# Optimization experiments

Hardware: AMD Instinct MI355X
Metric: run time of the kernel (lower is better)

## Reference

```python
"""Hybrid decoder trunk: 2 post-norm (DeepNorm) layers, each with parallel head groups.

Every layer runs a Hymba-style parallel token mixer. One combined input projection
produces all columns for two head groups:
  - FoX forgetting-attention group (8 heads x 64): causal softmax attention whose logits
    carry the cumulative data-dependent bias sum_{s<j<=t} log f_j, swept over 128-query blocks.
  - HGRN2 group (4 heads, key/state expansion 128, value dim 128): gated linear recurrence
    S_t = diag(f_t) S_{t-1} + (1-f_t)^T i_t, o_t = S_t^T q_t, with a learned per-layer lower
    bound on f and an RMSNorm + swish output gate, evaluated chunkwise.
Group outputs are concatenated and passed through one output projection. The channel mixer
is a gated MLP with a causal depthwise width-3 convolution between the up-projection and the
activation. Residuals use DeepNorm: x <- LayerNorm(alpha*x + sublayer(x)).

Inputs: x (BATCH, SEQ, D_MODEL) float32 plus per-layer stacked parameters.
Output: (BATCH, SEQ, D_MODEL).
"""
import jax, jax.numpy as jnp
from jax import lax

D_MODEL = 1024
BATCH = 4
SEQ = 8192
DEPTH = 2

N_ATTN_HEADS = 8
ATTN_HEAD_DIM = 64
ATTN_WIDTH = N_ATTN_HEADS * ATTN_HEAD_DIM
N_REC_HEADS = 4
REC_HEAD_DIM = 128
REC_WIDTH = N_REC_HEADS * REC_HEAD_DIM
D_MIX = ATTN_WIDTH + REC_WIDTH
IN_COLS = 3 * ATTN_WIDTH + N_ATTN_HEADS + 4 * REC_WIDTH
SPLIT_POINTS = (ATTN_WIDTH, 2 * ATTN_WIDTH, 3 * ATTN_WIDTH,
                3 * ATTN_WIDTH + N_ATTN_HEADS,
                3 * ATTN_WIDTH + N_ATTN_HEADS + REC_WIDTH,
                3 * ATTN_WIDTH + N_ATTN_HEADS + 2 * REC_WIDTH,
                3 * ATTN_WIDTH + N_ATTN_HEADS + 3 * REC_WIDTH)
D_FF = 2816
CONV_WIDTH = 3
FOX_BLOCK = 128
HGRN_CHUNK = 64
LN_EPS = 1e-5
RMS_EPS = 1e-6
DEEPNORM_ALPHA = (2.0 * DEPTH) ** 0.25
DEEPNORM_BETA = (8.0 * DEPTH) ** -0.25


def _layer_norm(x, g, b):
    xf = x.astype(jnp.float32)
    mu = jnp.mean(xf, axis=-1, keepdims=True)
    var = jnp.mean(jnp.square(xf - mu), axis=-1, keepdims=True)
    y = (xf - mu) * lax.rsqrt(var + LN_EPS)
    return (y * g.astype(jnp.float32) + b.astype(jnp.float32)).astype(x.dtype)


def _rms_norm_heads(x, g):
    xf = x.astype(jnp.float32)
    y = xf * lax.rsqrt(jnp.mean(jnp.square(xf), axis=-1, keepdims=True) + RMS_EPS)
    return y * g.astype(jnp.float32)


def _fox_attention(q, k, v, logf):
    B, H, S, D = q.shape
    n_blocks = S // FOX_BLOCK
    c = jnp.cumsum(logf.astype(jnp.float32), axis=-1)
    qf = q.astype(jnp.float32) * (D ** -0.5)
    kf = k.astype(jnp.float32)
    vf = v.astype(jnp.float32)
    q_blocks = qf.reshape(B, H, n_blocks, FOX_BLOCK, D).transpose(2, 0, 1, 3, 4)
    c_blocks = c.reshape(B, H, n_blocks, FOX_BLOCK).transpose(2, 0, 1, 3)
    key_pos = jnp.arange(S)

    def block(args):
        q_i, c_i, i = args
        s = jnp.einsum('bhqd,bhkd->bhqk', q_i, kf) + c_i[..., :, None] - c[..., None, :]
        q_pos = i * FOX_BLOCK + jnp.arange(FOX_BLOCK)
        s = jnp.where(key_pos[None, :] <= q_pos[:, None], s, -jnp.inf)
        p = jax.nn.softmax(s, axis=-1)
        return jnp.einsum('bhqk,bhkd->bhqd', p, vf)

    o = lax.map(block, (q_blocks, c_blocks, jnp.arange(n_blocks)))
    return o.transpose(1, 2, 0, 3, 4).reshape(B, H, S, D)


def _hgrn2_chunked(q, k, v, logf):
    B, H, S, DK = q.shape
    DV = v.shape[-1]
    C = HGRN_CHUNK
    n_chunks = S // C

    def to_chunks(t):
        return t.astype(jnp.float32).reshape(B, H, n_chunks, C, t.shape[-1]).transpose(2, 0, 1, 3, 4)

    qc, kc, vc, gc = to_chunks(q), to_chunks(k), to_chunks(v), to_chunks(logf)
    b = jnp.cumsum(gc, axis=-2)
    causal = jnp.tril(jnp.ones((C, C), dtype=bool))

    def step(state, inp):
        q_i, k_i, v_i, b_i = inp
        diff = b_i[..., :, None, :] - b_i[..., None, :, :]
        decay = jnp.where(causal[:, :, None], jnp.exp(jnp.minimum(diff, 0.0)), 0.0)
        scores = jnp.einsum('bhtd,bhsd,bhtsd->bhts', q_i, k_i, decay)
        o = jnp.einsum('bhts,bhse->bhte', scores, v_i) \
            + jnp.einsum('bhtd,bhde->bhte', q_i * jnp.exp(b_i), state)
        b_last = b_i[..., -1:, :]
        state = jnp.exp(b_last[..., 0, :])[..., None] * state \
            + jnp.einsum('bhsd,bhse->bhde', k_i * jnp.exp(b_last - b_i), v_i)
        return state, o

    state0 = jnp.zeros((B, H, DK, DV), jnp.float32)
    _, o = lax.scan(step, state0, (qc, kc, vc, b))
    return o.transpose(1, 2, 0, 3, 4).reshape(B, H, S, DV)


def _causal_depthwise_conv(h, w, bias):
    S = h.shape[1]
    hp = jnp.pad(h, ((0, 0), (CONV_WIDTH - 1, 0), (0, 0)))
    y = bias
    for j in range(CONV_WIDTH):
        y = y + w[j] * hp[:, j:j + S, :]
    return y


def setup_inputs(seed: int = 0) -> dict:
    key = jax.random.key(seed)
    ks = jax.random.split(key, 17)

    def nrm(k, shape, scale):
        return jax.random.normal(k, shape, jnp.float32) * scale

    col_scale = jnp.concatenate([
        jnp.ones((2 * ATTN_WIDTH,), jnp.float32),
        jnp.full((ATTN_WIDTH,), DEEPNORM_BETA, jnp.float32),
        jnp.ones((N_ATTN_HEADS + 2 * REC_WIDTH,), jnp.float32),
        jnp.full((REC_WIDTH,), DEEPNORM_BETA, jnp.float32),
        jnp.ones((REC_WIDTH,), jnp.float32)])

    return {
        'x': nrm(ks[0], (BATCH, SEQ, D_MODEL), 1.0),
        'ln_emb_g': 1.0 + nrm(ks[1], (D_MODEL,), 0.05),
        'ln_emb_b': nrm(ks[2], (D_MODEL,), 0.02),
        'w_in': nrm(ks[3], (DEPTH, D_MODEL, IN_COLS), D_MODEL ** -0.5) * col_scale,
        'fox_f_bias': 1.0 + nrm(ks[4], (DEPTH, N_ATTN_HEADS), 0.1),
        'fox_norm_g': 1.0 + nrm(ks[5], (DEPTH, ATTN_WIDTH), 0.05),
        'hgrn_lower_bounds': nrm(ks[6], (DEPTH, REC_WIDTH), 0.1),
        'hgrn_norm_g': 1.0 + nrm(ks[7], (DEPTH, REC_WIDTH), 0.05),
        'w_o': nrm(ks[8], (DEPTH, D_MIX, D_MODEL), D_MIX ** -0.5 * DEEPNORM_BETA),
        'ln_mix_g': 1.0 + nrm(ks[9], (DEPTH, D_MODEL), 0.05),
        'ln_mix_b': nrm(ks[10], (DEPTH, D_MODEL), 0.02),
        'w_up': nrm(ks[11], (DEPTH, D_MODEL, 2 * D_FF), D_MODEL ** -0.5 * DEEPNORM_BETA),
        'conv_w': nrm(ks[12], (DEPTH, CONV_WIDTH, 2 * D_FF), CONV_WIDTH ** -0.5),
        'conv_b': nrm(ks[13], (DEPTH, 2 * D_FF), 0.02),
        'w_down': nrm(ks[14], (DEPTH, D_FF, D_MODEL), D_FF ** -0.5 * DEEPNORM_BETA),
        'ln_ffn_g': 1.0 + nrm(ks[15], (DEPTH, D_MODEL), 0.05),
        'ln_ffn_b': nrm(ks[16], (DEPTH, D_MODEL), 0.02),
    }


def reference(x, ln_emb_g, ln_emb_b, w_in, fox_f_bias, fox_norm_g, hgrn_lower_bounds,
              hgrn_norm_g, w_o, ln_mix_g, ln_mix_b, w_up, conv_w, conv_b, w_down,
              ln_ffn_g, ln_ffn_b):
    B, S, _ = x.shape
    dtype = x.dtype

    lb_sm = jax.nn.softmax(hgrn_lower_bounds.astype(jnp.float32), axis=0)
    lb_cum = jnp.cumsum(lb_sm, axis=0)
    lower_bounds = lb_cum - lb_cum[0:1]

    def heads(t, n_heads):
        return t.reshape(B, S, n_heads, -1).transpose(0, 2, 1, 3)

    x = _layer_norm(x, ln_emb_g, ln_emb_b)

    for l in range(DEPTH):
        proj = x @ w_in[l]
        q_a, k_a, v_a, f_a, q_r, f_r, i_r, g_r = jnp.split(proj, SPLIT_POINTS, axis=-1)

        logf_a = jax.nn.log_sigmoid((f_a + fox_f_bias[l]).astype(jnp.float32)).transpose(0, 2, 1)
        o_a = _fox_attention(heads(q_a, N_ATTN_HEADS), heads(k_a, N_ATTN_HEADS),
                             heads(v_a, N_ATTN_HEADS), logf_a)
        o_a = _rms_norm_heads(o_a.transpose(0, 2, 1, 3),
                              fox_norm_g[l].reshape(N_ATTN_HEADS, ATTN_HEAD_DIM))
        o_a = o_a.reshape(B, S, ATTN_WIDTH)

        lb = lower_bounds[l]
        logf_r = jnp.logaddexp(jnp.log(lb),
                               jnp.log1p(-lb) + jax.nn.log_sigmoid(f_r.astype(jnp.float32)))
        k_r = -jnp.expm1(logf_r)
        o_r = _hgrn2_chunked(heads(jax.nn.silu(q_r), N_REC_HEADS), heads(k_r, N_REC_HEADS),
                             heads(i_r, N_REC_HEADS), heads(logf_r, N_REC_HEADS))
        o_r = _rms_norm_heads(o_r.transpose(0, 2, 1, 3),
                              hgrn_norm_g[l].reshape(N_REC_HEADS, REC_HEAD_DIM))
        o_r = o_r.reshape(B, S, REC_WIDTH) * jax.nn.silu(g_r.astype(jnp.float32))

        mix = jnp.concatenate([o_a, o_r], axis=-1).astype(dtype) @ w_o[l]
        x = _layer_norm(DEEPNORM_ALPHA * x + mix, ln_mix_g[l], ln_mix_b[l])

        h = _causal_depthwise_conv(x @ w_up[l], conv_w[l], conv_b[l])
        a, u = jnp.split(h, 2, axis=-1)
        ffn = (jax.nn.gelu(a, approximate=False) * u) @ w_down[l]
        x = _layer_norm(DEEPNORM_ALPHA * x + ffn, ln_ffn_g[l], ln_ffn_b[l])

    return x
```

## Files before the change

kernel.hip:

```cpp
#include <hip/hip_runtime.h>
#include <hip/hip_cooperative_groups.h>
#include <hip/hip_bf16.h>
#include <cstdio>
#include <cstdint>
#include <cmath>
namespace pg8 {
#define PG8_LAS __attribute__((address_space(3)))
typedef unsigned short bf16_t;
typedef short bf16x8 __attribute__((ext_vector_type(8)));
typedef float f32x4 __attribute__((ext_vector_type(4)));
typedef unsigned u32x4 __attribute__((ext_vector_type(4)));
constexpr int BM = 256, BK = 64, HALF = 128, HTB = HALF * BK * 2  , STAGE_BYTES = 8 * HTB, NXCD = 8, WGM = 4;

__host__ __device__ __forceinline__ int lds_byte(int r, int c) { const int st = (r >> 4) * 2 + (c >> 5), rr = r & 15, cc = c & 31, ob = rr * 64 + cc * 2; return st * 1024 + (ob ^ (((ob >> 9) & 1) << 5)); }
__host__ __device__ __forceinline__ void stage_rc(int b, int& R, int& C) { const int st = b / 1024, sb = b % 1024, swz = sb ^ (((sb >> 9) & 1) << 5); R = (st >> 1) * 16 + swz / 64; C = (st & 1) * 32 + (swz % 64) / 2; }
__host__ __device__ __forceinline__ int perm32(int rho) { const int n = rho >> 4, i = rho & 15; return 8 * (i >> 2) + 4 * n + (i & 3); }

struct Unit { int pm, pn; };
struct Gemm { const bf16_t* A; const bf16_t* Bt; int M, N, K; };

struct StaticOrder {
    int nM, nN, nwg, G, c;
    __host__ __device__ void init(int M, int N, int G_, int c_) { nM = M / BM; nN = N / BM; nwg = nM * nN; G = G_; c = c_; }
    __host__ __device__ bool next(int i, Unit& u) const {
// ... 611 lines not shown
    asm volatile("s_waitcnt vmcnt(0)" ::: "memory");
    __syncthreads();
    if (threadIdx.x == 0) {
        unsigned* bar = b.bar; unsigned xq = b.x; asm volatile("" : "+s"(bar), "+s"(xq));
        __builtin_amdgcn_s_waitcnt(0);
        unsigned nloc = b.st[0], nx = b.st[1];
        if (nloc == 0u) { xcd_barrier_complete(bar, xq, nloc, nx); b.st[0] = nloc; b.st[1] = nx; }
        const unsigned old = xb_add(&bar[XB_XSUB(xq)], 1u);
        const unsigned gen = old / nloc;
        if (old + 1u == (gen + 1u) * nloc) {
            __builtin_amdgcn_fence(__ATOMIC_RELEASE, "agent");
            asm volatile("s_waitcnt vmcnt(0)" ::: "memory");
            const unsigned og = xb_add(&bar[XB_TOP], 1u);
            const unsigned tg = og / nx;
            if (og + 1u == (tg + 1u) * nx) xb_add(&bar[XB_TOPGEN], 1u);
            else XB_SPIN(xb_ld(&bar[XB_TOPGEN]) == tg, bar);
            __builtin_amdgcn_fence(__ATOMIC_ACQUIRE, "agent");
            xb_add(&bar[XB_XGEN(xq)], 1u);
            asm volatile("s_waitcnt vmcnt(0)" ::: "memory");
        } else {
            XB_SPIN(xb_ld(&bar[XB_XGEN(xq)]) == gen, bar);
            __builtin_amdgcn_fence(__ATOMIC_ACQUIRE, "agent");
            asm volatile("s_waitcnt vmcnt(0)" ::: "memory");
        }
    }
    __syncthreads();
}

struct Ptrs {
    const float *x, *ln_emb_g, *ln_emb_b, *w_in, *fox_f_bias, *fox_norm_g, *hlb, *hgrn_norm_g, *w_o, *ln_mix_g, *ln_mix_b, *w_up, *conv_w, *conv_b, *w_down, *ln_ffn_g, *ln_ffn_b;
    float* out; unsigned char* ws;
};

__device__ __forceinline__ void prologue_weights(const Ptrs& P, LAS unsigned char* lds, int gw, int NGW, int wave, int lane, int gtid, int nthr) {
    LAS float* scr = (LAS float*)(lds + wave * 16384);
    bf16* win = (bf16*)(P.ws + WS_WIN); bf16* wo = (bf16*)(P.ws + WS_WO); bf16* wup = (bf16*)(P.ws + WS_WUP); bf16* wdn = (bf16*)(P.ws + WS_WDN);
    constexpr int IT0 = 16 * 48, IT1 = 16 * 64, IT2 = 16 * 32, IT3 = 44 * 16 * 4, IT7 = 44 * 32;
    constexpr int PER_LAYER = IT0 + IT1 + IT2 + IT3 + IT7;
    for (int it = gw; it < 2 * PER_LAYER; it += NGW) {
        const int l = it / PER_LAYER; int r = it % PER_LAYER;
        const float* wi = P.w_in + (size_t)l * 1024 * INC; const float* wu = P.w_up + (size_t)l * 1024 * 2 * DFF;
        bf16* winl = win + (size_t)l * NPROJ * 1024; bf16* wupl = wup + (size_t)l * 2 * DFF * 1024;
        if (r < IT0) { p0_transpose_item(wi, INC, 1024, 1536, winl, 0, scr, r, lane); continue; } r -= IT0;
        if (r < IT1) { p0_transpose_item(wi + 1544, INC, 1024, 2048, winl, 1536, scr, r, lane); continue; } r -= IT1;
        if (r < IT2) { p0_transpose_item(P.w_o + (size_t)l * 1024 * 1024, 1024, 1024, 1024, wo + (size_t)l * 1024 * 1024, 0, scr, r, lane); continue; } r -= IT2;
        if (r < IT3) { const int sgm = r >> 6, ri = r & 63; p0_transpose_item(wu + ((sgm & 1) ? DFF : 0) + (sgm >> 1) * 128, 2 * DFF, 1024, 128, wupl, sgm * 128, scr, ri, lane); continue; } r -= IT3;
        p0_transpose_item(P.w_down + (size_t)l * DFF * 1024, 1024, DFF, 1024, wdn + (size_t)l * 1024 * DFF, 0, scr, r, lane);
    }
    float* wfa = (float*)(P.ws + WS_WFA);
    for (int i = gtid; i < 2 * 8 * 1024; i += nthr) { const int l = i >> 13, j = (i >> 10) & 7, k = i & 1023; wfa[i] = P.w_in[(size_t)l * 1024 * INC + (size_t)k * INC + 1536 + j]; }
}


template <int LN_NR, bool FA> __device__ __forceinline__ void ln_phase(const float* xsrc, const bf16* xsrcb, const bf16* add, float alpha, float* xdst, bf16* XN, const float* g, const float* bta, const float* wfa, int wfa_ld, const float* fbias, float* lfa,
                                         LAS float* wl, int gw, int NGW, int lane, int tid) {
    if (FA && wfa_ld == 0) { for (int i = tid; i < 8 * 1024 / 4; i += NWAVES * 64) ((LAS f32x4*)wl)[i] = ((const f32x4*)wfa)[i]; __syncthreads(); }
    else if (FA) {
        for (int k = tid; k < 1024; k += NWAVES * 64) { const f32x4 a = *(const f32x4*)(wfa + (size_t)k * wfa_ld), b = *(const f32x4*)(wfa + (size_t)k * wfa_ld + 4);
            wl[k] = a.x; wl[1024 + k] = a.y; wl[2048 + k] = a.z; wl[3072 + k] = a.w; wl[4096 + k] = b.x; wl[5120 + k] = b.y; wl[6144 + k] = b.z; wl[7168 + k] = b.w; }
        __syncthreads(); }
    f32x4 gv[4], bv[4];
#pragma unroll
    for (int j = 0; j < 4; ++j) { gv[j] = ((const f32x4*)g)[lane + 64 * j]; bv[j] = ((const f32x4*)bta)[lane + 64 * j]; }
    const float fb = (FA && lane < 8) ? fbias[lane] : 0.f;
#pragma nounroll
    for (int m0 = gw; m0 < M; m0 += LN_NR * NGW) {
        f32x4 v[LN_NR][4]; unsigned long long av[LN_NR][4];
#pragma unroll
        for (int r = 0; r < LN_NR; ++r) { const int m = m0 + r * NGW;
            if (xsrc) { const GAS f32x4* xr = (const GAS f32x4*)(xsrc + (size_t)m * D) + lane;
#pragma unroll
                for (int j = 0; j < 4; ++j) v[r][j] = xr[64 * j]; }
            else { const GAS unsigned long long* xr = (const GAS unsigned long long*)(xsrcb + (size_t)m * D) + lane;
#pragma unroll
                for (int j = 0; j < 4; ++j) { const unsigned long long a = xr[64 * j]; const unsigned lo = (unsigned)a, hi = (unsigned)(a >> 32);
                    v[r][j] = (f32x4){__uint_as_float(lo << 16), __uint_as_float(lo & 0xffff0000u), __uint_as_float(hi << 16), __uint_as_float(hi & 0xffff0000u)}; } }
            if (add) { const GAS unsigned long long* ar = (const GAS unsigned long long*)(add + (size_t)m * D) + lane;
#pragma unroll
                for (int j = 0; j < 4; ++j) av[r][j] = ar[64 * j]; } }
#pragma unroll
        for (int r = 0; r < LN_NR; ++r) { const int m = m0 + r * NGW; float s = 0.f;
            if (add) {
#pragma unroll
                for (int j = 0; j < 4; ++j) { const unsigned lo = (unsigned)av[r][j], hi = (unsigned)(av[r][j] >> 32);
                    v[r][j] = v[r][j] * alpha + (f32x4){__uint_as_float(lo << 16), __uint_as_float(lo & 0xffff0000u), __uint_as_float(hi << 16), __uint_as_float(hi & 0xffff0000u)}; } }
#pragma unroll
            for (int j = 0; j < 4; ++j) s += (v[r][j].x + v[r][j].y) + (v[r][j].z + v[r][j].w);
            const float mean = wave_sum(s) * (1.f / D); float s2 = 0.f;
#pragma unroll
            for (int j = 0; j < 4; ++j) { v[r][j] = v[r][j] - mean; s2 += (v[r][j].x * v[r][j].x + v[r][j].y * v[r][j].y) + (v[r][j].z * v[r][j].z + v[r][j].w * v[r][j].w); }
            const float rstd = 1.f / sqrtf(wave_sum(s2) * (1.f / D) + LN_EPS);
#pragma unroll
            for (int j = 0; j < 4; ++j) v[r][j] = (v[r][j] * rstd) * gv[j] + bv[j];
            if (XN) { GAS unsigned long long* o8 = (GAS unsigned long long*)(XN + (size_t)m * D) + lane;
#pragma unroll
                for (int j = 0; j < 4; ++j) o8[64 * j] = (unsigned long long)pk2(v[r][j].x, v[r][j].y) | ((unsigned long long)pk2(v[r][j].z, v[r][j].w) << 32); }
            if (xdst) { GAS f32x4* o = (GAS f32x4*)(xdst + (size_t)m * D) + lane;
#pragma unroll
                for (int j = 0; j < 4; ++j) o[64 * j] = v[r][j]; }
            if (FA) { float mine = 0.f;
#pragma unroll
                for (int h = 0; h < 8; ++h) { float d = 0.f;
#pragma unroll
                    for (int j = 0; j < 4; ++j) { const f32x4 w = ((const LAS f32x4*)wl)[h * 256 + lane + 64 * j]; d += (v[r][j].x * w.x + v[r][j].y * w.y) + (v[r][j].z * w.z + v[r][j].w * w.w); }
                    d = wave_sum(d); if (lane == h) mine = d; }
                if (lane < 8) { const float z = mine + fb; lfa[(size_t)m * 8 + lane] = fminf(z, 0.f) - __logf(1.0f + __expf(-fabsf(z))); } } }
    }
}

__device__ __forceinline__ void cumsum_phase(const float* lfa, float* c2, int b, LAS float* scr, int tid, int wave, int lane) {
    const f32x4* src = (const f32x4*)(lfa + ((size_t)b * SEQ + 16 * tid) * 8);
    float a[16][8];
#pragma unroll
    for (int i = 0; i < 16; ++i) { const f32x4 p = src[2 * i], q = src[2 * i + 1]; a[i][0] = p.x; a[i][1] = p.y; a[i][2] = p.z; a[i][3] = p.w; a[i][4] = q.x; a[i][5] = q.y; a[i][6] = q.z; a[i][7] = q.w; }
#pragma unroll
    for (int i = 1; i < 16; ++i)
#pragma unroll
        for (int h = 0; h < 8; ++h) a[i][h] += a[i - 1][h];
    float off[8];
#pragma unroll
    for (int h = 0; h < 8; ++h) { float t = a[15][h], inc = t;
#pragma unroll
        for (int o = 1; o < 64; o <<= 1) { const float u = __shfl_up(inc, o); if (lane >= o) inc += u; }
        off[h] = inc - t; if (lane == 63) scr[wave * 8 + h] = inc; }
    __syncthreads();
#pragma unroll
    for (int h = 0; h < 8; ++h) { float p = 0.f; for (int w = 0; w < wave; ++w) p += scr[w * 8 + h]; off[h] += p; }
#pragma unroll
    for (int h = 0; h < 8; ++h) { f32x4* dst = (f32x4*)(c2 + ((size_t)(b * 8 + h)) * SEQ + 16 * tid);
#pragma unroll
        for (int i4 = 0; i4 < 4; ++i4) dst[i4] = (f32x4){(a[4 * i4][h] + off[h]) * LOG2E, (a[4 * i4 + 1][h] + off[h]) * LOG2E, (a[4 * i4 + 2][h] + off[h]) * LOG2E, (a[4 * i4 + 3][h] + off[h]) * LOG2E}; }
    __syncthreads();
}

#ifndef THR_EXTRA
#define THR_EXTRA 0.0f
#endif
__device__ __forceinline__ void fox_norms(const bf16* QA, const bf16* KA, unsigned* kmax, unsigned* qmax, int gw, int lane) {
    if (gw >= M / 16) return;
    float kq = 0.f, qq = 0.f;
#pragma unroll 4
    for (int i = 0; i < 16; ++i) { const size_t off = ((size_t)(16 * gw + i)) * 512 + lane * 8;
        const v4u kv = *(const v4u*)(KA + off), qv = *(const v4u*)(QA + off); float sk = 0.f, sq = 0.f;
#pragma unroll
        for (int j = 0; j < 4; ++j) { const float k0 = __uint_as_float(kv[j] << 16), k1 = __uint_as_float(kv[j] & 0xffff0000u), q0 = __uint_as_float(qv[j] << 16), q1 = __uint_as_float(qv[j] & 0xffff0000u); sk += k0 * k0 + k1 * k1; sq += q0 * q0 + q1 * q1; }
        sk += __shfl_xor(sk, 1); sk += __shfl_xor(sk, 2); sk += __shfl_xor(sk, 4); sq += __shfl_xor(sq, 1); sq += __shfl_xor(sq, 2); sq += __shfl_xor(sq, 4);
        kq = fmaxf(kq, sk); qq = fmaxf(qq, sq); }
    if ((lane & 7) == 0) { const int row0 = 16 * gw, b = row0 / SEQ, qb = (row0 % SEQ) / 256, h = lane >> 3;
        atomicMax(kmax + b * 8 + h, __float_as_uint(kq)); atomicMax(qmax + (b * 8 + h) * 32 + qb, __float_as_uint(qq)); }
}
__device__ __forceinline__ void fox_tstart(const float* c2, const unsigned* kmax, const unsigned* qmax, unsigned* tsout, int u) {
    if (u >= 1024) return;
    const int bh = u & 31, qb = u >> 5, q0 = qb * 256;
    const float kn = sqrtf(__uint_as_float(kmax[bh])) * 1.01f, qn = sqrtf(__uint_as_float(qmax[bh * 32 + qb])) * 1.01f;
    const float* cb = c2 + (size_t)bh * SEQ; const float thr = -152.0f - qn * kn - THR_EXTRA;
    const float cq0 = cb[q0];
    int T = q0 / 64 - 1;
// ... 75 lines not shown
          for (int jj = 0; jj < 2; ++jj) { const int sb = 2 * (w & 1) + jj; f32x4 p = (f32x4){0.f, 0.f, 0.f, 0.f};
              if (sb <= tb) {
#pragma unroll
                  for (int kk = 0; kk < 4; ++kk) { const bf16x8 A = *(const LAS bf16x8*)(QT + (16 * tb + n16) * QT_P + (32 * kk + 8 * g) * 2), B = *(const LAS bf16x8*)(KT + (16 * sb + n16) * QT_P + (32 * kk + 8 * g) * 2); p = MFMA16(A, B, p); }
                  if (sb == tb) {
#pragma unroll
                      for (int i = 0; i < 4; ++i) if (n16 > 4 * g + i) p[i] = 0.f; } }
#pragma unroll
              for (int i = 0; i < 4; ++i) *(LAS unsigned short*)(PB + (16 * tb + 4 * g + i) * KH_P + (16 * sb + n16) * 2) = (unsigned short)f2bf(p[i]); } }
        __syncthreads();
        bf16x8 vB[2];
#pragma unroll
        for (int kk = 0; kk < 2; ++kk) vB[kk] = *(const LAS bf16x8*)(VT + (16 * w + n16) * KH_P + (32 * kk + 8 * g) * 2);
#pragma unroll
        for (int mt = 0; mt < 4; ++mt) { f32x4 acc = (f32x4){0.f, 0.f, 0.f, 0.f};
#pragma unroll
            for (int kk = 0; kk < 2; ++kk) { const bf16x8 A = *(const LAS bf16x8*)(PB + (16 * mt + n16) * KH_P + (32 * kk + 8 * g) * 2); acc = MFMA16(A, vB[kk], acc); }
            *(unsigned long long*)(OI + (((size_t)it * 8 + w) * 4 + mt) * 256 + lane * 4) = (unsigned long long)cvtpk(acc[0], acc[1]) | ((unsigned long long)cvtpk(acc[2], acc[3]) << 32); }
#pragma unroll
        for (int j = 0; j < 8; ++j) { f32x4 acc = (f32x4){0.f, 0.f, 0.f, 0.f};
#pragma unroll
            for (int kk = 0; kk < 2; ++kk) { const bf16x8 A = *(const LAS bf16x8*)(KH + (16 * j + n16) * KH_P + (32 * kk + 8 * g) * 2); acc = MFMA16(A, vB[kk], acc); }
            { const int bh_ = it >> 7; const size_t T0_ = (size_t)(bh_ >> 2) * SEQ + 64 * (it & 127);
              *(unsigned long long*)((bf16*)(LF + (T0_ + 8 * w + j) * 512 + (bh_ & 3) * 128) + lane * 4) = (unsigned long long)cvtpk(acc[0], acc[1]) | ((unsigned long long)cvtpk(acc[2], acc[3]) << 32); } }
    }
    __syncthreads();
}
typedef unsigned u32x2 __attribute__((ext_vector_type(2)));
__device__ __forceinline__ f32x4 up4(u32x2 v) { return (f32x4){__uint_as_float(v.x << 16), __uint_as_float(v.x & 0xffff0000u), __uint_as_float(v.y << 16), __uint_as_float(v.y & 0xffff0000u)}; }
__device__ __forceinline__ void hgrn_scan(int task, float* LF, const float* DLg, int lane) {
    if (task >= 16 * 64) return;
    const int bh = task >> 6, wj = task & 63, g = lane >> 4;
    bf16* up = (bf16*)(LF + ((size_t)(bh >> 2) * SEQ + wj) * 512 + (bh & 3) * 128) + lane * 4;
    const float* dlp = DLg + (size_t)bh * 128 * 128 + 16 * (wj & 7) + 4 * g;
    f32x4 S = (f32x4){0.f, 0.f, 0.f, 0.f};
    u32x2 ub[8]; f32x4 db[8];
#pragma unroll
    for (int k = 0; k < 8; ++k) { ub[k] = *(const u32x2*)(up + (size_t)k * 65536); db[k] = *(const f32x4*)(dlp + (size_t)k * 128); }
#pragma nounroll
    for (int c0 = 0; c0 < SEQ / 64; c0 += 8) {
        u32x2 un[8]; f32x4 dn[8];
        if (c0 + 8 < SEQ / 64) {
#pragma unroll
            for (int k = 0; k < 8; ++k) { un[k] = *(const u32x2*)(up + (size_t)(c0 + 8 + k) * 65536); dn[k] = *(const f32x4*)(dlp + (size_t)(c0 + 8 + k) * 128); } }
        else {
#pragma unroll
            for (int k = 0; k < 8; ++k) { un[k] = (u32x2){0u, 0u}; dn[k] = (f32x4){0.f, 0.f, 0.f, 0.f}; } }
#pragma unroll
        for (int k = 0; k < 8; ++k) { *(u32x2*)(up + (size_t)(c0 + k) * 65536) = (u32x2){cvtpk(S[0], S[1]), cvtpk(S[2], S[3])}; S = S * db[k] + up4(ub[k]); }
#pragma unroll
        for (int k = 0; k < 8; ++k) { ub[k] = un[k]; db[k] = dn[k]; }
    }
}
__device__ __forceinline__ void hgrn_out_phase(int first, int stride, const float* LF, const bf16* QS, const bf16* OI, const bf16* GQ, const float* gnorm, bf16* MIX, LAS unsigned char* lds) {
    int tid_ = threadIdx.x; asm volatile("" : "+v"(tid_)); const int tid = tid_, lane = tid & 63, w = __builtin_amdgcn_readfirstlane(tid >> 6), n16 = lane & 15, g = lane >> 4;
    if (first >= NITEMS) return;
    LAS float* RS = (LAS float*)(lds + O_RS);
    bf16x8 qf[4][4]; u32x2 oif[4], sp[8]; unsigned short gq[16];
#define HO_LOAD(IT) do { const int bh_ = (IT) >> 7, hc_ = (bh_ & 3) * 128; const size_t T0_ = (size_t)(bh_ >> 2) * SEQ + 64 * ((IT) & 127); \
      _Pragma("unroll") for (int mt = 0; mt < 4; ++mt) { _Pragma("unroll") for (int kk = 0; kk < 4; ++kk) qf[mt][kk] = *(const bf16x8*)(QS + (size_t)(IT) * 8192 + (16 * mt + n16) * 128 + 32 * kk + 8 * g); \
          oif[mt] = *(const u32x2*)(OI + (((size_t)(IT) * 8 + w) * 4 + mt) * 256 + lane * 4); \
          _Pragma("unroll") for (int i = 0; i < 4; ++i) gq[4 * mt + i] = GQ[(T0_ + 16 * mt + 4 * g + i) * 512 + hc_ + 16 * w + n16]; } \
      _Pragma("unroll") for (int j = 0; j < 8; ++j) sp[j] = *(const u32x2*)((const bf16*)(LF + (T0_ + 8 * w + j) * 512 + hc_) + lane * 4); } while (0)
    HO_LOAD(first);
    int par = 0;
    for (int it = first; it < NITEMS; it += stride, par ^= 1) {
        const int bh = it >> 7, hc = (bh & 3) * 128; const size_t T0 = (size_t)(bh >> 2) * SEQ + 64 * (it & 127);
        const float gn = gnorm[hc + 16 * w + n16];
        f32x4 o[4], gf[4];
#pragma unroll
        for (int mt = 0; mt < 4; ++mt) { f32x4 acc = up4(oif[mt]); gf[mt] = (f32x4){bf2f(gq[4 * mt]), bf2f(gq[4 * mt + 1]), bf2f(gq[4 * mt + 2]), bf2f(gq[4 * mt + 3])};
#pragma unroll
            for (int kk = 0; kk < 4; ++kk) acc = MFMA16(qf[mt][kk], __builtin_bit_cast(bf16x8, (v4u){sp[2 * kk].x, sp[2 * kk].y, sp[2 * kk + 1].x, sp[2 * kk + 1].y}), acc);
            o[mt] = acc; }
        asm volatile("" ::: "memory");
        if (it + stride < NITEMS) HO_LOAD(it + stride);
        LAS float* RSc = RS + par * 512;
#pragma unroll
        for (int mt = 0; mt < 4; ++mt) { f32x4 q = o[mt] * o[mt];
#pragma unroll
            for (int sh = 1; sh < 16; sh <<= 1) { q[0] += __shfl_xor(q[0], sh); q[1] += __shfl_xor(q[1], sh); q[2] += __shfl_xor(q[2], sh); q[3] += __shfl_xor(q[3], sh); }
            if (n16 == 0) *(LAS f32x4*)(RSc + w * 64 + 16 * mt + 4 * g) = q; }
        asm volatile("s_waitcnt lgkmcnt(0)\n\ts_barrier" ::: "memory");
#pragma unroll
        for (int mt = 0; mt < 4; ++mt) { f32x4 tot = (f32x4){0.f, 0.f, 0.f, 0.f};
#pragma unroll
            for (int ww = 0; ww < 8; ++ww) tot += *(const LAS f32x4*)(RSc + ww * 64 + 16 * mt + 4 * g);
#pragma unroll
            for (int i = 0; i < 4; ++i) { const float r = __builtin_amdgcn_rsqf(tot[i] * (1.f / 128.f) + RMS_EPS); const float val = o[mt][i] * r * gn * gf[mt][i];
                MIX[(T0 + 16 * mt + 4 * g + i) * 1024 + 512 + hc + 16 * w + n16] = (unsigned short)f2bf(val); } }
    }
    __syncthreads();
#undef HO_LOAD
}
}
namespace cg = cooperative_groups;
#ifndef PHM
#define PHM 0xffff
#endif
#define PH(b) if constexpr ((PHM >> (b)) & 1)
#ifndef DUPP
#define DUPP 0
#endif
#define GSYNC() do { xcd_barrier(xbar); if (DUPP == 9) xcd_barrier(xbar); } while (0)
#ifndef PG8_SP2_
#define PG8_SP2_ true
#endif
#ifndef PG8_ALIGN_UP
#define PG8_ALIGN_UP true
#endif
#ifndef PG8_ALIGN_
#define PG8_ALIGN_ true
#endif
#define REP(k) for (int rep_ = 0; rep_ < ((DUPP == (k)) ? 2 : 1); ++rep_)
struct Args { Ptrs p; };
#define FRESH_IDS() int tid = threadIdx.x; asm volatile("" : "+v"(tid)); const int lane = tid & 63, wave = __builtin_amdgcn_readfirstlane(tid >> 6); const int gw = bx * NWAVES + wave, gtid = bx * (NWAVES * 64) + tid; (void)lane; (void)gw; (void)gtid;
__global__ void __launch_bounds__(NWAVES * 64, 2) fwd_megakernel(Args args) {
    extern __shared__ __attribute__((aligned(16))) unsigned char lds_raw[];
    cg::grid_group grid = cg::this_grid();
    const Ptrs& P = args.p;
    LAS unsigned char* lds = (LAS unsigned char*)lds_raw;
    volatile LAS int* MISC = (volatile LAS int*)(lds + MISC_OFF);
    const int G = gridDim.x, bx = blockIdx.x;
    const int NGW = G * NWAVES, nthr = G * NWAVES * 64;
    unsigned char* ws = P.ws;
    unsigned* ctl = (unsigned*)(ws + WS_CTL);
    if (threadIdx.x < 32) ((LAS unsigned*)(lds + MISC_OFF))[threadIdx.x] = 0u;
    __syncthreads();
    const XcdBarrier xbar = xcd_barrier_post(ctl + CW_BAR, (volatile LAS unsigned*)(lds + MISC_OFF) + 8);
    float* c2 = (float*)(ws + WS_C2); float* lfa = (float*)(ws + WS_LFA); const float* wfa = (const float*)(ws + WS_WFA);
    bf16* XN = (bf16*)(ws + WS_XN); bf16* slot0 = (bf16*)(ws + WS_SLOT0); bf16* MIX = (bf16*)(ws + WS_MIX); bf16* GB = (bf16*)(ws + WS_G); bf16* SUB = (bf16*)(ws + WS_SUB);

    REP(5) PH(0) { FRESH_IDS(); prologue_weights(P, lds, gw, NGW, wave, lane, gtid, nthr); }
    __syncthreads();
    PH(1) { FRESH_IDS(); ln_phase<2, true>(P.x, nullptr, nullptr, 1.f, nullptr, XN, P.ln_emb_g, P.ln_emb_b, P.w_in + 1536, INC, P.fox_f_bias, lfa, (LAS float*)lds, gw, NGW, lane, tid); }
    grid.sync();

#pragma nounroll
    for (int l = 0; l < 2; ++l) {
        PH(2) if (bx < BATCH) { FRESH_IDS(); cumsum_phase(lfa, c2, bx, (LAS float*)lds, tid, wave, lane); }
        REP(1) { if (rep_) GSYNC();
        PH(3) { pg8::Gemm g{XN, (const bf16*)(ws + WS_WIN) + (size_t)l * NPROJ * 1024, M, NPROJ, D}; pg8::StaticOrder S; S.init(M, NPROJ, G, bx);
          pg8::EpiProj E{slot0, P.hlb, l, attn_body::C2};
          pg8::gemm_phase<pg8::EpiProj, pg8::StaticOrder, PG8_ALIGN_, PG8_SP2_>(lds, g, S, E); } }
        GSYNC();
        PH(5) { FRESH_IDS(); fox_norms(slot0, slot0 + pg8::SLOT_ELEMS, ctl + CW_KMAX + 32 * l, ctl + CW_QMAX + 1024 * l, gw, lane); }
        REP(4) { if (rep_) GSYNC();
        PH(4) hg::hgrn_prep(bx, G, slot0 + 3 * pg8::SLOT_ELEMS, (float*)(slot0 + 4 * pg8::SLOT_ELEMS), slot0 + 6 * pg8::SLOT_ELEMS, slot0 + 7 * pg8::SLOT_ELEMS, nullptr, (bf16*)(ws + WS_HQS), (bf16*)(ws + WS_HOI), (float*)(ws + WS_HDL), lds); }
        GSYNC();
        PH(4) { FRESH_IDS(); hg::hgrn_scan(gw, (float*)(slot0 + 4 * pg8::SLOT_ELEMS), (const float*)(ws + WS_HDL), lane);
                if (gw >= 1024) fox_tstart(c2, ctl + CW_KMAX + 32 * l, ctl + CW_QMAX + 1024 * l, ctl + CW_TS + 1024 * l, gtid - 1024 * 64); }
        GSYNC();
#ifndef DUP_MIX
#define DUP_MIX 0
#endif
        for (int rep = 0; rep < (DUP_MIX ? 2 : 1); ++rep) { unsigned* ctr = ctl + 64 * (l + 2 * rep); const bool do_h = (rep == 0) || (DUP_MIX & 1), do_a = (rep == 0) || (DUP_MIX & 2);
          const bf16* QA = slot0; const bf16* KA = slot0 + pg8::SLOT_ELEMS; const bf16* VA = slot0 + 2 * pg8::SLOT_ELEMS;
          int nxt_it = 0, nxt_ts = 0; if (threadIdx.x == 0) { nxt_it = (int)atomicAdd(ctr, 1u); nxt_ts = (nxt_it < 1024) ? (int)ctl[CW_TS + 1024 * l + (nxt_it & 31) + 32 * (31 - (nxt_it >> 5))] : 0; }
          for (;;) {
              FRESH_IDS();
              if (tid == 0) { MISC[16] = nxt_it; MISC[17] = nxt_ts; }
              __syncthreads();
              const int it = MISC[16], its = MISC[17];
              __syncthreads();
              if (it >= 1024) break;
              if (tid == 0) { nxt_it = (int)atomicAdd(ctr, 1u); nxt_ts = (nxt_it < 1024) ? (int)ctl[CW_TS + 1024 * l + (nxt_it & 31) + 32 * (31 - (nxt_it >> 5))] : 0; }
              PH(5) if (do_a) { const int idx = it, qb = 31 - (idx >> 5), bh = idx & 31;
                     attn_body::attn_unit<60>(bh >> 3, bh & 7, qb, (const attn_body::bf16*)QA, (const attn_body::bf16*)KA, (const attn_body::bf16*)VA, (attn_body::bf16*)MIX, c2, P.fox_norm_g + l * 512, (int)__builtin_amdgcn_readfirstlane(its), (char*)lds_raw); }
          }
          PH(4) if (do_h) hg::hgrn_out_phase(bx, G, (const float*)(slot0 + 4 * pg8::SLOT_ELEMS), (const bf16*)(ws + WS_HQS), (const bf16*)(ws + WS_HOI), slot0 + 7 * pg8::SLOT_ELEMS, P.hgrn_norm_g + l * 512, MIX, lds);
          if (DUP_MIX && rep == 0) GSYNC(); }
        GSYNC();
        REP(6) { if (rep_) GSYNC();
        PH(6) { pg8::Gemm g{MIX, (const bf16*)(ws + WS_WO) + (size_t)l * 1024 * 1024, M, D, D}; pg8::StaticOrder S; S.init(M, D, G, bx);
          pg8::EpiBf16<0> E{SUB, D, nullptr, 0, 0, 1.f};
          pg8::gemm_phase<pg8::EpiBf16<0>, pg8::StaticOrder, PG8_ALIGN_, PG8_SP2_>(lds, g, S, E); } }
        GSYNC();
        REP(3) { if (rep_) GSYNC();
        PH(1) { FRESH_IDS(); ln_phase<4, false>(nullptr, XN, SUB, DN_ALPHA, nullptr, (DUPP == 3 && rep_ == 0) ? (bf16*)(ws + 200 * MiB) : XN, P.ln_mix_g + l * D, P.ln_mix_b + l * D, nullptr, 0, nullptr, nullptr, (LAS float*)lds, gw, NGW, lane, tid); } }
        GSYNC();
        REP(2) { if (rep_) GSYNC();
        PH(7) { pg8::Gemm g{XN, (const bf16*)(ws + WS_WUP) + (size_t)l * 2 * DFF * 1024, M, 2 * DFF, D}; pg8::StaticOrder S; S.init(M, 2 * DFF, G, bx);
          pg8::EpiGate E{GB, (float*)(ws + WS_HALO), P.conv_w + (size_t)l * 3 * 2 * DFF, P.conv_b + (size_t)l * 2 * DFF};
          pg8::gemm_phase<pg8::EpiGate, pg8::StaticOrder, PG8_ALIGN_UP, PG8_SP2_>(lds, g, S, E); } }
        GSYNC();
        REP(8) { if (rep_) GSYNC();
        PH(8) { FRESH_IDS(); gate_fixup((const float*)(ws + WS_HALO), P.conv_w + (size_t)l * 3 * 2 * DFF, P.conv_b + (size_t)l * 2 * DFF, GB, gtid, nthr); } }
        GSYNC();
        REP(7) { if (rep_) GSYNC();
        PH(6) { pg8::Gemm g{GB, (const bf16*)(ws + WS_WDN) + (size_t)l * 1024 * DFF, M, D, DFF}; pg8::StaticOrder S; S.init(M, D, G, bx);
          pg8::EpiBf16<0> E{SUB, D, nullptr, 0, 0, 1.f};
          pg8::gemm_phase<pg8::EpiBf16<0>, pg8::StaticOrder, PG8_ALIGN_, PG8_SP2_>(lds, g, S, E); } }
        GSYNC();
        if (l == 0) { PH(1) { FRESH_IDS(); ln_phase<2, true>(nullptr, XN, SUB, DN_ALPHA, nullptr, XN, P.ln_ffn_g, P.ln_ffn_b, wfa + 8 * 1024, 0, P.fox_f_bias + 8, lfa, (LAS float*)lds, gw, NGW, lane, tid); } GSYNC(); }
        else PH(1) { FRESH_IDS(); ln_phase<4, false>(nullptr, XN, SUB, DN_ALPHA, P.out, nullptr, P.ln_ffn_g + D, P.ln_ffn_b + D, nullptr, 0, nullptr, nullptr, (LAS float*)lds, gw, NGW, lane, tid); }
    }
}

extern "C" void kernel_launch(void* const* d_in, const int* in_sizes, int n_in, void* d_out, int out_size, void* d_ws, size_t ws_size, hipStream_t stream) {
    static int grid = 0;
    if (grid == 0) {
        if (n_in != 17 || in_sizes[0] != M * D || out_size != M * D || ws_size < WS_END) { fprintf(stderr, "kernel_launch: unexpected shapes: n_in %d in0 %d out %d ws %zu\n", n_in, n_in > 0 ? in_sizes[0] : -1, out_size, ws_size); grid = -1; return; }
        int dev = 0, cus = 0, per_cu = 0;
        if (hipGetDevice(&dev) != hipSuccess || hipDeviceGetAttribute(&cus, hipDeviceAttributeMultiprocessorCount, dev) != hipSuccess) { fprintf(stderr, "kernel_launch: device query failed\n"); grid = -1; return; }
        if (hipFuncSetAttribute((const void*)fwd_megakernel, hipFuncAttributeMaxDynamicSharedMemorySize, LDS_BYTES) != hipSuccess) { fprintf(stderr, "kernel_launch: hipFuncSetAttribute failed\n"); grid = -1; return; }
        if (hipOccupancyMaxActiveBlocksPerMultiprocessor(&per_cu, (const void*)fwd_megakernel, NWAVES * 64, LDS_BYTES) != hipSuccess || per_cu < 1) { fprintf(stderr, "kernel_launch: occupancy query says %d blocks/CU\n", per_cu); per_cu = 1; }
        (void)hipGetLastError();
        if (cus < 256) { fprintf(stderr, "kernel_launch: this kernel's phase maps need 256 co-resident workgroups (one per CU); the device has %d CUs\n", cus); grid = -1; return; }
        grid = 256;
    }
    if (grid < 0) return;
    (void)hipMemsetAsync((char*)d_ws + WS_CTL, 0, CTL_ZERO_BYTES, stream);
    Args a{};
    const float** pp = (const float**)&a.p;
    for (int i = 0; i < 17; ++i) pp[i] = (const float*)d_in[i];
    a.p.out = (float*)d_out; a.p.ws = (unsigned char*)d_ws;
    void* kargs[] = {&a};
    const hipError_t e = hipLaunchCooperativeKernel((const void*)fwd_megakernel, dim3(grid), dim3(NWAVES * 64), kargs, LDS_BYTES, stream);
    if (e != hipSuccess) fprintf(stderr, "kernel_launch: cooperative launch failed: %s (grid %d)\n", hipGetErrorString(e), grid);
}
```

Before: 2.517 ms.

## Stage HGRN output tiles through LDS for coalesced loads/stores; widen LN row batching

Rewrites the HGRN output phase to load the Q and gate tiles with wide coalesced vector loads into padded LDS tiles. It double-buffers two items in flight and writes normalized outputs to an LDS tile, then stores them to MIX as 16-byte rows instead of scattered 2-byte stores. The LayerNorm phase gains a compile-time ADD flag, and the FA variants now process 4 rows per wave instead of 2, adding more memory-level parallelism at the cost of registers. This adds extra barriers and LDS use in the output phase.

```diff
diff --git a/kernel.hip b/kernel.hip
--- a/kernel.hip
+++ b/kernel.hip
@@ -687,7 +687,7 @@
 }
 
 
-template <int LN_NR, bool FA> __device__ __forceinline__ void ln_phase(const float* xsrc, const bf16* xsrcb, const bf16* add, float alpha, float* xdst, bf16* XN, const float* g, const float* bta, const float* wfa, int wfa_ld, const float* fbias, float* lfa,
+template <int LN_NR, bool FA, bool ADD> __device__ __forceinline__ void ln_phase(const float* xsrc, const bf16* xsrcb, const bf16* add, float alpha, float* xdst, bf16* XN, const float* g, const float* bta, const float* wfa, int wfa_ld, const float* fbias, float* lfa,
                                          LAS float* wl, int gw, int NGW, int lane, int tid) {
     if (FA && wfa_ld == 0) { for (int i = tid; i < 8 * 1024 / 4; i += NWAVES * 64) ((LAS f32x4*)wl)[i] = ((const f32x4*)wfa)[i]; __syncthreads(); }
     else if (FA) {
@@ -700,7 +700,7 @@
     const float fb = (FA && lane < 8) ? fbias[lane] : 0.f;
 #pragma nounroll
     for (int m0 = gw; m0 < M; m0 += LN_NR * NGW) {
-        f32x4 v[LN_NR][4]; unsigned long long av[LN_NR][4];
+        f32x4 v[LN_NR][4]; unsigned long long av[ADD ? LN_NR : 1][4];
 #pragma unroll
         for (int r = 0; r < LN_NR; ++r) { const int m = m0 + r * NGW;
             if (xsrc) { const GAS f32x4* xr = (const GAS f32x4*)(xsrc + (size_t)m * D) + lane;
@@ -710,12 +710,12 @@
 #pragma unroll
                 for (int j = 0; j < 4; ++j) { const unsigned long long a = xr[64 * j]; const unsigned lo = (unsigned)a, hi = (unsigned)(a >> 32);
                     v[r][j] = (f32x4){__uint_as_float(lo << 16), __uint_as_float(lo & 0xffff0000u), __uint_as_float(hi << 16), __uint_as_float(hi & 0xffff0000u)}; } }
-            if (add) { const GAS unsigned long long* ar = (const GAS unsigned long long*)(add + (size_t)m * D) + lane;
+            if (ADD) { const GAS unsigned long long* ar = (const GAS unsigned long long*)(add + (size_t)m * D) + lane;
 #pragma unroll
                 for (int j = 0; j < 4; ++j) av[r][j] = ar[64 * j]; } }
 #pragma unroll
         for (int r = 0; r < LN_NR; ++r) { const int m = m0 + r * NGW; float s = 0.f;
-            if (add) {
+            if (ADD) {
 #pragma unroll
                 for (int j = 0; j < 4; ++j) { const unsigned lo = (unsigned)av[r][j], hi = (unsigned)(av[r][j] >> 32);
                     v[r][j] = v[r][j] * alpha + (f32x4){__uint_as_float(lo << 16), __uint_as_float(lo & 0xffff0000u), __uint_as_float(hi << 16), __uint_as_float(hi & 0xffff0000u)}; } }
@@ -733,11 +733,11 @@
             if (xdst) { GAS f32x4* o = (GAS f32x4*)(xdst + (size_t)m * D) + lane;
 #pragma unroll
                 for (int j = 0; j < 4; ++j) o[64 * j] = v[r][j]; }
-            if (FA) { float mine = 0.f;
+            if (FA) { float mine = 0.f; const LAS f32x4* wlr = (const LAS f32x4*)wl; asm volatile("" : "+v"(wlr));
 #pragma unroll
                 for (int h = 0; h < 8; ++h) { float d = 0.f;
 #pragma unroll
-                    for (int j = 0; j < 4; ++j) { const f32x4 w = ((const LAS f32x4*)wl)[h * 256 + lane + 64 * j]; d += (v[r][j].x * w.x + v[r][j].y * w.y) + (v[r][j].z * w.z + v[r][j].w * w.w); }
+                    for (int j = 0; j < 4; ++j) { const f32x4 w = wlr[h * 256 + lane + 64 * j]; d += (v[r][j].x * w.x + v[r][j].y * w.y) + (v[r][j].z * w.z + v[r][j].w * w.w); }
                     d = wave_sum(d); if (lane == h) mine = d; }
                 if (lane < 8) { const float z = mine + fb; lfa[(size_t)m * 8 + lane] = fminf(z, 0.f) - __logf(1.0f + __expf(-fabsf(z))); } } }
     }
@@ -919,46 +919,61 @@
         for (int k = 0; k < 8; ++k) { ub[k] = un[k]; db[k] = dn[k]; }
     }
 }
+struct OutSet { v4u qc[2], gc[2]; u32x2 oif[4], sp[8]; };
 __device__ __forceinline__ void hgrn_out_phase(int first, int stride, const float* LF, const bf16* QS, const bf16* OI, const bf16* GQ, const float* gnorm, bf16* MIX, LAS unsigned char* lds) {
     int tid_ = threadIdx.x; asm volatile("" : "+v"(tid_)); const int tid = tid_, lane = tid & 63, w = __builtin_amdgcn_readfirstlane(tid >> 6), n16 = lane & 15, g = lane >> 4;
     if (first >= NITEMS) return;
-    LAS float* RS = (LAS float*)(lds + O_RS);
-    bf16x8 qf[4][4]; u32x2 oif[4], sp[8]; unsigned short gq[16];
-#define HO_LOAD(IT) do { const int bh_ = (IT) >> 7, hc_ = (bh_ & 3) * 128; const size_t T0_ = (size_t)(bh_ >> 2) * SEQ + 64 * ((IT) & 127); \
-      _Pragma("unroll") for (int mt = 0; mt < 4; ++mt) { _Pragma("unroll") for (int kk = 0; kk < 4; ++kk) qf[mt][kk] = *(const bf16x8*)(QS + (size_t)(IT) * 8192 + (16 * mt + n16) * 128 + 32 * kk + 8 * g); \
-          oif[mt] = *(const u32x2*)(OI + (((size_t)(IT) * 8 + w) * 4 + mt) * 256 + lane * 4); \
-          _Pragma("unroll") for (int i = 0; i < 4; ++i) gq[4 * mt + i] = GQ[(T0_ + 16 * mt + 4 * g + i) * 512 + hc_ + 16 * w + n16]; } \
-      _Pragma("unroll") for (int j = 0; j < 8; ++j) sp[j] = *(const u32x2*)((const bf16*)(LF + (T0_ + 8 * w + j) * 512 + hc_) + lane * 4); } while (0)
-    HO_LOAD(first);
-    int par = 0;
-    for (int it = first; it < NITEMS; it += stride, par ^= 1) {
-        const int bh = it >> 7, hc = (bh & 3) * 128; const size_t T0 = (size_t)(bh >> 2) * SEQ + 64 * (it & 127);
-        const float gn = gnorm[hc + 16 * w + n16];
-        f32x4 o[4], gf[4];
-#pragma unroll
-        for (int mt = 0; mt < 4; ++mt) { f32x4 acc = up4(oif[mt]); gf[mt] = (f32x4){bf2f(gq[4 * mt]), bf2f(gq[4 * mt + 1]), bf2f(gq[4 * mt + 2]), bf2f(gq[4 * mt + 3])};
-#pragma unroll
-            for (int kk = 0; kk < 4; ++kk) acc = MFMA16(qf[mt][kk], __builtin_bit_cast(bf16x8, (v4u){sp[2 * kk].x, sp[2 * kk].y, sp[2 * kk + 1].x, sp[2 * kk + 1].y}), acc);
-            o[mt] = acc; }
-        asm volatile("" ::: "memory");
-        if (it + stride < NITEMS) HO_LOAD(it + stride);
-        LAS float* RSc = RS + par * 512;
-#pragma unroll
-        for (int mt = 0; mt < 4; ++mt) { f32x4 q = o[mt] * o[mt];
-#pragma unroll
-            for (int sh = 1; sh < 16; sh <<= 1) { q[0] += __shfl_xor(q[0], sh); q[1] += __shfl_xor(q[1], sh); q[2] += __shfl_xor(q[2], sh); q[3] += __shfl_xor(q[3], sh); }
-            if (n16 == 0) *(LAS f32x4*)(RSc + w * 64 + 16 * mt + 4 * g) = q; }
-        asm volatile("s_waitcnt lgkmcnt(0)\n\ts_barrier" ::: "memory");
-#pragma unroll
-        for (int mt = 0; mt < 4; ++mt) { f32x4 tot = (f32x4){0.f, 0.f, 0.f, 0.f};
-#pragma unroll
-            for (int ww = 0; ww < 8; ++ww) tot += *(const LAS f32x4*)(RSc + ww * 64 + 16 * mt + 4 * g);
-#pragma unroll
-            for (int i = 0; i < 4; ++i) { const float r = __builtin_amdgcn_rsqf(tot[i] * (1.f / 128.f) + RMS_EPS); const float val = o[mt][i] * r * gn * gf[mt][i];
-                MIX[(T0 + 16 * mt + 4 * g + i) * 1024 + 512 + hc + 16 * w + n16] = (unsigned short)f2bf(val); } }
+    constexpr int TP = 272, TILE = 64 * TP;
+    LAS unsigned char* QTL = lds;
+    LAS unsigned char* GTL = lds + 2 * TILE;
+    LAS unsigned char* OT = lds + 4 * TILE;
+    LAS float* RS = (LAS float*)(lds + 5 * TILE + 1024);
+    const int cr0 = tid >> 4, cc = (tid & 15) * 8;
+#define HO_LOAD(S, IT) do { const int bh_ = (IT) >> 7, hc_ = (bh_ & 3) * 128; const size_t T0_ = (size_t)(bh_ >> 2) * SEQ + 64 * ((IT) & 127); \
+      S.qc[0] = *(const v4u*)(QS + (size_t)(IT) * 8192 + cr0 * 128 + cc); S.qc[1] = *(const v4u*)(QS + (size_t)(IT) * 8192 + (cr0 + 32) * 128 + cc); \
+      S.gc[0] = *(const v4u*)(GQ + (T0_ + cr0) * 512 + hc_ + cc); S.gc[1] = *(const v4u*)(GQ + (T0_ + cr0 + 32) * 512 + hc_ + cc); \
+      _Pragma("unroll") for (int mt = 0; mt < 4; ++mt) S.oif[mt] = *(const u32x2*)(OI + (((size_t)(IT) * 8 + w) * 4 + mt) * 256 + lane * 4); \
+      _Pragma("unroll") for (int j = 0; j < 8; ++j) S.sp[j] = *(const u32x2*)((const bf16*)(LF + (T0_ + 8 * w + j) * 512 + hc_) + lane * 4); } while (0)
+#define HO_STAGE(S, P) do { *(LAS v4u*)(QTL + (P) * TILE + cr0 * TP + cc * 2) = S.qc[0]; *(LAS v4u*)(QTL + (P) * TILE + (cr0 + 32) * TP + cc * 2) = S.qc[1]; \
+      *(LAS v4u*)(GTL + (P) * TILE + cr0 * TP + cc * 2) = S.gc[0]; *(LAS v4u*)(GTL + (P) * TILE + (cr0 + 32) * TP + cc * 2) = S.gc[1]; } while (0)
+#define HO_BAR() asm volatile("s_waitcnt lgkmcnt(0)\n\ts_barrier" ::: "memory")
+#define HO_ITER(CUR, NXT, P, IT) do { \
+      const int bh = (IT) >> 7, hc = (bh & 3) * 128; const size_t T0 = (size_t)(bh >> 2) * SEQ + 64 * ((IT) & 127); \
+      const float gn = gnorm[hc + 16 * w + n16]; \
+      const LAS unsigned char* qt = QTL + (P) * TILE; const LAS unsigned char* gt = GTL + (P) * TILE; LAS float* RSc = RS + (P) * 512; \
+      f32x4 o[4]; \
+      _Pragma("unroll") for (int mt = 0; mt < 4; ++mt) { f32x4 acc = up4(CUR.oif[mt]); \
+          _Pragma("unroll") for (int kk = 0; kk < 4; ++kk) acc = MFMA16(*(const LAS bf16x8*)(qt + (16 * mt + n16) * TP + (32 * kk + 8 * g) * 2), \
+                                   __builtin_bit_cast(bf16x8, (v4u){CUR.sp[2 * kk].x, CUR.sp[2 * kk].y, CUR.sp[2 * kk + 1].x, CUR.sp[2 * kk + 1].y}), acc); \
+          o[mt] = acc; } \
+      _Pragma("unroll") for (int mt = 0; mt < 4; ++mt) { f32x4 q = o[mt] * o[mt]; \
+          _Pragma("unroll") for (int sh = 1; sh < 16; sh <<= 1) { q[0] += __shfl_xor(q[0], sh); q[1] += __shfl_xor(q[1], sh); q[2] += __shfl_xor(q[2], sh); q[3] += __shfl_xor(q[3], sh); } \
+          if (n16 == 0) *(LAS f32x4*)(RSc + w * 64 + 16 * mt + 4 * g) = q; } \
+      HO_BAR();                                                              \
+      _Pragma("unroll") for (int mt = 0; mt < 4; ++mt) { f32x4 tot = (f32x4){0.f, 0.f, 0.f, 0.f}; \
+          _Pragma("unroll") for (int ww = 0; ww < 8; ++ww) tot += *(const LAS f32x4*)(RSc + ww * 64 + 16 * mt + 4 * g); \
+          _Pragma("unroll") for (int i = 0; i < 4; ++i) { const int t = 16 * mt + 4 * g + i, e = 16 * w + n16; const float r = __builtin_amdgcn_rsqf(tot[i] * (1.f / 128.f) + RMS_EPS); \
+              const float gate = bf2f(*(const LAS unsigned short*)(gt + t * TP + e * 2)); \
+              *(LAS unsigned short*)(OT + t * TP + e * 2) = (unsigned short)f2bf(o[mt][i] * r * gn * gate); } } \
+      if ((IT) + stride < NITEMS) HO_STAGE(NXT, (P) ^ 1);                    \
+      HO_BAR();                                                              \
+      { const v4u o0 = *(const LAS v4u*)(OT + cr0 * TP + cc * 2), o1 = *(const LAS v4u*)(OT + (cr0 + 32) * TP + cc * 2); \
+        *(v4u*)(MIX + (T0 + cr0) * 1024 + 512 + hc + cc) = o0; *(v4u*)(MIX + (T0 + cr0 + 32) * 1024 + 512 + hc + cc) = o1; } \
+      if ((IT) + 2 * stride < NITEMS) HO_LOAD(CUR, (IT) + 2 * stride); } while (0)
+    OutSet A, B;
+    HO_LOAD(A, first);
+    if (first + stride < NITEMS) HO_LOAD(B, first + stride); else B = A;
+    HO_STAGE(A, 0);
+    HO_BAR();
+    for (int it = first; it < NITEMS; it += 2 * stride) {
+        HO_ITER(A, B, 0, it);
+        if (it + stride < NITEMS) HO_ITER(B, A, 1, it + stride);
     }
     __syncthreads();
 #undef HO_LOAD
+#undef HO_STAGE
+#undef HO_BAR
+#undef HO_ITER
 }
 }
 namespace cg = cooperative_groups;
@@ -978,6 +993,9 @@
 #endif
 #ifndef PG8_ALIGN_
 #define PG8_ALIGN_ true
+#endif
+#ifndef CIDX
+#define CIDX bx
 #endif
 #define REP(k) for (int rep_ = 0; rep_ < ((DUPP == (k)) ? 2 : 1); ++rep_)
 struct Args { Ptrs p; };
@@ -1000,14 +1018,14 @@
 
     REP(5) PH(0) { FRESH_IDS(); prologue_weights(P, lds, gw, NGW, wave, lane, gtid, nthr); }
     __syncthreads();
-    PH(1) { FRESH_IDS(); ln_phase<2, true>(P.x, nullptr, nullptr, 1.f, nullptr, XN, P.ln_emb_g, P.ln_emb_b, P.w_in + 1536, INC, P.fox_f_bias, lfa, (LAS float*)lds, gw, NGW, lane, tid); }
+    PH(1) { FRESH_IDS(); ln_phase<4, true, false>(P.x, nullptr, nullptr, 1.f, nullptr, XN, P.ln_emb_g, P.ln_emb_b, P.w_in + 1536, INC, P.fox_f_bias, lfa, (LAS float*)lds, gw, NGW, lane, tid); }
     grid.sync();
 
 #pragma nounroll
     for (int l = 0; l < 2; ++l) {
         PH(2) if (bx < BATCH) { FRESH_IDS(); cumsum_phase(lfa, c2, bx, (LAS float*)lds, tid, wave, lane); }
         REP(1) { if (rep_) GSYNC();
-        PH(3) { pg8::Gemm g{XN, (const bf16*)(ws + WS_WIN) + (size_t)l * NPROJ * 1024, M, NPROJ, D}; pg8::StaticOrder S; S.init(M, NPROJ, G, bx);
+        PH(3) { pg8::Gemm g{XN, (const bf16*)(ws + WS_WIN) + (size_t)l * NPROJ * 1024, M, NPROJ, D}; pg8::StaticOrder S; S.init(M, NPROJ, G, CIDX);
           pg8::EpiProj E{slot0, P.hlb, l, attn_body::C2};
           pg8::gemm_phase<pg8::EpiProj, pg8::StaticOrder, PG8_ALIGN_, PG8_SP2_>(lds, g, S, E); } }
         GSYNC();
@@ -1039,15 +1057,15 @@
           if (DUP_MIX && rep == 0) GSYNC(); }
         GSYNC();
         REP(6) { if (rep_) GSYNC();
-        PH(6) { pg8::Gemm g{MIX, (const bf16*)(ws + WS_WO) + (size_t)l * 1024 * 1024, M, D, D}; pg8::StaticOrder S; S.init(M, D, G, bx);
+        PH(6) { pg8::Gemm g{MIX, (const bf16*)(ws + WS_WO) + (size_t)l * 1024 * 1024, M, D, D}; pg8::StaticOrder S; S.init(M, D, G, CIDX);
           pg8::EpiBf16<0> E{SUB, D, nullptr, 0, 0, 1.f};
           pg8::gemm_phase<pg8::EpiBf16<0>, pg8::StaticOrder, PG8_ALIGN_, PG8_SP2_>(lds, g, S, E); } }
         GSYNC();
         REP(3) { if (rep_) GSYNC();
-        PH(1) { FRESH_IDS(); ln_phase<4, false>(nullptr, XN, SUB, DN_ALPHA, nullptr, (DUPP == 3 && rep_ == 0) ? (bf16*)(ws + 200 * MiB) : XN, P.ln_mix_g + l * D, P.ln_mix_b + l * D, nullptr, 0, nullptr, nullptr, (LAS float*)lds, gw, NGW, lane, tid); } }
+        PH(1) { FRESH_IDS(); ln_phase<4, false, true>(nullptr, XN, SUB, DN_ALPHA, nullptr, (DUPP == 3 && rep_ == 0) ? (bf16*)(ws + 200 * MiB) : XN, P.ln_mix_g + l * D, P.ln_mix_b + l * D, nullptr, 0, nullptr, nullptr, (LAS float*)lds, gw, NGW, lane, tid); } }
         GSYNC();
         REP(2) { if (rep_) GSYNC();
-        PH(7) { pg8::Gemm g{XN, (const bf16*)(ws + WS_WUP) + (size_t)l * 2 * DFF * 1024, M, 2 * DFF, D}; pg8::StaticOrder S; S.init(M, 2 * DFF, G, bx);
+        PH(7) { pg8::Gemm g{XN, (const bf16*)(ws + WS_WUP) + (size_t)l * 2 * DFF * 1024, M, 2 * DFF, D}; pg8::StaticOrder S; S.init(M, 2 * DFF, G, CIDX);
           pg8::EpiGate E{GB, (float*)(ws + WS_HALO), P.conv_w + (size_t)l * 3 * 2 * DFF, P.conv_b + (size_t)l * 2 * DFF};
           pg8::gemm_phase<pg8::EpiGate, pg8::StaticOrder, PG8_ALIGN_UP, PG8_SP2_>(lds, g, S, E); } }
         GSYNC();
@@ -1055,12 +1073,12 @@
         PH(8) { FRESH_IDS(); gate_fixup((const float*)(ws + WS_HALO), P.conv_w + (size_t)l * 3 * 2 * DFF, P.conv_b + (size_t)l * 2 * DFF, GB, gtid, nthr); } }
         GSYNC();
         REP(7) { if (rep_) GSYNC();
-        PH(6) { pg8::Gemm g{GB, (const bf16*)(ws + WS_WDN) + (size_t)l * 1024 * DFF, M, D, DFF}; pg8::StaticOrder S; S.init(M, D, G, bx);
+        PH(6) { pg8::Gemm g{GB, (const bf16*)(ws + WS_WDN) + (size_t)l * 1024 * DFF, M, D, DFF}; pg8::StaticOrder S; S.init(M, D, G, CIDX);
           pg8::EpiBf16<0> E{SUB, D, nullptr, 0, 0, 1.f};
           pg8::gemm_phase<pg8::EpiBf16<0>, pg8::StaticOrder, PG8_ALIGN_, PG8_SP2_>(lds, g, S, E); } }
         GSYNC();
-        if (l == 0) { PH(1) { FRESH_IDS(); ln_phase<2, true>(nullptr, XN, SUB, DN_ALPHA, nullptr, XN, P.ln_ffn_g, P.ln_ffn_b, wfa + 8 * 1024, 0, P.fox_f_bias + 8, lfa, (LAS float*)lds, gw, NGW, lane, tid); } GSYNC(); }
-        else PH(1) { FRESH_IDS(); ln_phase<4, false>(nullptr, XN, SUB, DN_ALPHA, P.out, nullptr, P.ln_ffn_g + D, P.ln_ffn_b + D, nullptr, 0, nullptr, nullptr, (LAS float*)lds, gw, NGW, lane, tid); }
+        if (l == 0) { PH(1) { FRESH_IDS(); ln_phase<4, true, true>(nullptr, XN, SUB, DN_ALPHA, nullptr, XN, P.ln_ffn_g, P.ln_ffn_b, wfa + 8 * 1024, 0, P.fox_f_bias + 8, lfa, (LAS float*)lds, gw, NGW, lane, tid); } GSYNC(); }
+        else PH(1) { FRESH_IDS(); ln_phase<4, false, true>(nullptr, XN, SUB, DN_ALPHA, P.out, nullptr, P.ln_ffn_g + D, P.ln_ffn_b + D, nullptr, 0, nullptr, nullptr, (LAS float*)lds, gw, NGW, lane, tid); }
     }
 }
 
```

Measured after the change: 2.491 ms. About the same (-1.0%).
